# Kernel optimization log

Hardware: AMD Instinct MI355X
Metric: run time of the kernel (lower is better)

Reference implementation:

```python
"""Hybrid streaming-encoder residual block (DEPTH layers), chunk-causal.

Per layer (macaron layout, pre-RMSNorm, plain residual adds):
  h = h + 0.5 * SwiGLU_1(RMSNorm(h))
  h = h + W_out [ ChunkRelAttn(group A) || MultiScalePool(group B) ]   (parallel head groups,
        both fed by ONE combined input projection of RMSNorm(h))
  h = h + CrossAttn(RMSNorm(h), RMSNorm(mem))                          (4 heads, 256 memory tokens)
  h = h + 0.5 * SwiGLU_2(RMSNorm(h))
final RMSNorm.

Inputs:  x (BATCH, SEQ, D_MODEL) float32, mem (BATCH, 256, D_MODEL) float32, plus weights.
Output:  (BATCH, SEQ, D_MODEL).
"""
import jax, jax.numpy as jnp
from jax import lax

D_MODEL = 2048
BATCH = 16
SEQ = 2048
DEPTH = 1

CHUNK = 64
LEFT_CHUNKS = 8
BAND = (LEFT_CHUNKS + 1) * CHUNK

D_MIX = D_MODEL
D_ATTN = D_MIX // 2
ATTN_HEADS = 16
ATTN_HEAD_DIM = D_ATTN // ATTN_HEADS
REL_CLIP = 128
D_POOL = D_MIX - D_ATTN
POOL_WINDOWS = (2, 4, 8, 16)
N_POOL_GROUPS = len(POOL_WINDOWS)
POOL_GROUP_DIM = D_POOL // N_POOL_GROUPS
D_IN = 3 * D_ATTN + D_POOL

N_MEM = 256
CROSS_HEADS = 4
CROSS_HEAD_DIM = 128
D_CROSS = CROSS_HEADS * CROSS_HEAD_DIM

D_FF = ((8 * D_MODEL // 3) + 255) // 256 * 256
FFN_RES_WEIGHT = 0.5
EPS = 1e-6
NEG_INF = -1e30


def rmsnorm(x, g):
    xf = x.astype(jnp.float32)
    y = xf * lax.rsqrt(jnp.mean(xf * xf, axis=-1, keepdims=True) + EPS)
    return (y * g.astype(jnp.float32)).astype(x.dtype)


def swiglu(x, w_gate, w_up, w_down):
    return (jax.nn.silu(x @ w_gate) * (x @ w_up)) @ w_down


def chunk_rel_attention(q, k, v, rel_table):
    """q,k,v: (B, S, H, Dh). Each chunk of CHUNK queries attends to its own chunk and
    the LEFT_CHUNKS previous chunks (a BAND-long key band), plus a per-head learned bias
    indexed by the clipped relative distance (query pos - key pos)."""
    B, S, H, Dh = q.shape
    nc = S // CHUNK
    pad = LEFT_CHUNKS * CHUNK
    kp = jnp.pad(k, ((0, 0), (pad, 0), (0, 0), (0, 0)))
    vp = jnp.pad(v, ((0, 0), (pad, 0), (0, 0), (0, 0)))
    q_band = pad + jnp.arange(CHUNK)
    rel = q_band[:, None] - jnp.arange(BAND)[None, :]
    rel_idx = jnp.clip(rel, -REL_CLIP, REL_CLIP) + REL_CLIP
    bias = rel_table[:, rel_idx].astype(jnp.float32)
    scale = Dh ** -0.5
    qc = q.reshape(B, nc, CHUNK, H, Dh).transpose(1, 0, 2, 3, 4)

    def one_chunk(args):
        c, qb = args
        start = c * CHUNK
        kb = lax.dynamic_slice_in_dim(kp, start, BAND, axis=1)
        vb = lax.dynamic_slice_in_dim(vp, start, BAND, axis=1)
        s = jnp.einsum('bqhd,bkhd->bhqk', qb, kb).astype(jnp.float32) * scale + bias[None]
        valid = (start + jnp.arange(BAND)) >= pad
        s = jnp.where(valid[None, None, None, :], s, NEG_INF)
        p = jax.nn.softmax(s, axis=-1).astype(vb.dtype)
        return jnp.einsum('bhqk,bkhd->bqhd', p, vb)

    out = lax.map(one_chunk, (jnp.arange(nc), qc))
    return out.transpose(1, 0, 2, 3, 4).reshape(B, S, H * Dh)


def multiscale_pool(u, w_pool, pool_scale):
    """u: (B, S, D_POOL) split into N_POOL_GROUPS channel groups; group g takes the
    trailing mean over POOL_WINDOWS[g] frames (cumulative-sum form, fewer frames at the
    start) minus the frame itself, then a per-group linear map and per-channel scale."""
    B, S, _ = u.shape
    uf = u.astype(jnp.float32)
    cs = jnp.concatenate([jnp.zeros((B, 1, D_POOL), jnp.float32), jnp.cumsum(uf, axis=1)], axis=1)
    t = jnp.arange(S)
    diffs = []
    for g, w in enumerate(POOL_WINDOWS):
        lo = jnp.maximum(t + 1 - w, 0)
        count = (t + 1 - lo).astype(jnp.float32)
        csg = cs[..., g * POOL_GROUP_DIM:(g + 1) * POOL_GROUP_DIM]
        mean = (csg[:, 1:] - csg[:, lo]) / count[None, :, None]
        diffs.append(mean - uf[..., g * POOL_GROUP_DIM:(g + 1) * POOL_GROUP_DIM])
    d = jnp.stack(diffs, axis=2).astype(u.dtype)
    y = jnp.einsum('bsgc,gcd->bsgd', d, w_pool).reshape(B, S, D_POOL)
    return y * pool_scale


def memory_cross_attention(h, mem, w_cq, w_ckv, w_co):
    B, S, _ = h.shape
    q = (h @ w_cq).reshape(B, S, CROSS_HEADS, CROSS_HEAD_DIM)
    kv = mem @ w_ckv
    k = kv[..., :D_CROSS].reshape(B, N_MEM, CROSS_HEADS, CROSS_HEAD_DIM)
    v = kv[..., D_CROSS:].reshape(B, N_MEM, CROSS_HEADS, CROSS_HEAD_DIM)
    s = jnp.einsum('bshd,bmhd->bhsm', q, k).astype(jnp.float32) * (CROSS_HEAD_DIM ** -0.5)
    p = jax.nn.softmax(s, axis=-1).astype(v.dtype)
    o = jnp.einsum('bhsm,bmhd->bshd', p, v).reshape(B, S, D_CROSS)
    return o @ w_co


def setup_inputs(seed: int = 0) -> dict:
    key = jax.random.key(seed)
    ks = jax.random.split(key, 24)
    f32 = jnp.float32

    def w(k, shape, fan_in):
        return jax.random.normal(k, shape, f32) * (fan_in ** -0.5)

    def gain(k, shape):
        return 1.0 + 0.05 * jax.random.normal(k, shape, f32)

    L = DEPTH
    return {
        "x": jax.random.normal(ks[0], (BATCH, SEQ, D_MODEL), f32),
        "mem": jax.random.normal(ks[1], (BATCH, N_MEM, D_MODEL), f32),
        "ffn1_norm": gain(ks[2], (L, D_MODEL)),
        "ffn1_w_gate": w(ks[3], (L, D_MODEL, D_FF), D_MODEL),
        "ffn1_w_up": w(ks[4], (L, D_MODEL, D_FF), D_MODEL),
        "ffn1_w_down": w(ks[5], (L, D_FF, D_MODEL), D_FF),
        "mix_norm": gain(ks[6], (L, D_MODEL)),
        "w_in": w(ks[7], (L, D_MODEL, D_IN), D_MODEL),
        "rel_bias": 0.5 * jax.random.normal(ks[8], (L, ATTN_HEADS, 2 * REL_CLIP + 1), f32),
        "w_pool": w(ks[9], (L, N_POOL_GROUPS, POOL_GROUP_DIM, POOL_GROUP_DIM), POOL_GROUP_DIM),
        "pool_scale": gain(ks[10], (L, D_POOL)),
        "w_out": w(ks[11], (L, D_MIX, D_MODEL), D_MIX),
        "cross_norm": gain(ks[12], (L, D_MODEL)),
        "mem_norm": gain(ks[13], (L, D_MODEL)),
        "w_cq": w(ks[14], (L, D_MODEL, D_CROSS), D_MODEL),
        "w_ckv": w(ks[15], (L, D_MODEL, 2 * D_CROSS), D_MODEL),
        "w_co": w(ks[16], (L, D_CROSS, D_MODEL), D_CROSS),
        "ffn2_norm": gain(ks[17], (L, D_MODEL)),
        "ffn2_w_gate": w(ks[18], (L, D_MODEL, D_FF), D_MODEL),
        "ffn2_w_up": w(ks[19], (L, D_MODEL, D_FF), D_MODEL),
        "ffn2_w_down": w(ks[20], (L, D_FF, D_MODEL), D_FF),
        "final_norm": gain(ks[21], (D_MODEL,)),
    }


def reference(x, mem, ffn1_norm, ffn1_w_gate, ffn1_w_up, ffn1_w_down, mix_norm, w_in,
              rel_bias, w_pool, pool_scale, w_out, cross_norm, mem_norm, w_cq, w_ckv, w_co,
              ffn2_norm, ffn2_w_gate, ffn2_w_up, ffn2_w_down, final_norm):
    B, S, _ = x.shape
    h = x
    for l in range(DEPTH):
        h = h + FFN_RES_WEIGHT * swiglu(rmsnorm(h, ffn1_norm[l]), ffn1_w_gate[l], ffn1_w_up[l], ffn1_w_down[l])
        z = rmsnorm(h, mix_norm[l]) @ w_in[l]
        q = z[..., 0 * D_ATTN:1 * D_ATTN].reshape(B, S, ATTN_HEADS, ATTN_HEAD_DIM)
        k = z[..., 1 * D_ATTN:2 * D_ATTN].reshape(B, S, ATTN_HEADS, ATTN_HEAD_DIM)
        v = z[..., 2 * D_ATTN:3 * D_ATTN].reshape(B, S, ATTN_HEADS, ATTN_HEAD_DIM)
        u = z[..., 3 * D_ATTN:]
        y_attn = chunk_rel_attention(q, k, v, rel_bias[l])
        y_pool = multiscale_pool(u, w_pool[l], pool_scale[l])
        h = h + jnp.concatenate([y_attn, y_pool], axis=-1) @ w_out[l]
        h = h + memory_cross_attention(rmsnorm(h, cross_norm[l]), rmsnorm(mem, mem_norm[l]),
                                       w_cq[l], w_ckv[l], w_co[l])
        h = h + FFN_RES_WEIGHT * swiglu(rmsnorm(h, ffn2_norm[l]), ffn2_w_gate[l], ffn2_w_up[l], ffn2_w_down[l])
    return rmsnorm(h, final_norm)
```

## Files before the change

kernel.hip:

```cpp
#include <hip/hip_runtime.h>
#include <hip/hip_cooperative_groups.h>
#include <cstdio>
#include <cstdint>
namespace cg = cooperative_groups;

#define LAS __attribute__((address_space(3)))
typedef unsigned short bf16_t;
typedef short bf16x8 __attribute__((ext_vector_type(8)));
typedef float f32x4 __attribute__((ext_vector_type(4)));
typedef float f32x2 __attribute__((ext_vector_type(2)));
typedef unsigned u32x4 __attribute__((ext_vector_type(4)));
typedef unsigned u32x2 __attribute__((ext_vector_type(2)));

constexpr int BATCH = 16, SEQ = 2048, DM = 2048, MTOK = BATCH * SEQ;
constexpr int DFF = 5632, DIN = 4096, DATT = 1024, DPOOL = 1024, NMEM = 256, DCROSS = 512;
constexpr int NREL = 257;
constexpr float EPS = 1e-6f;
constexpr float LOG2E = 1.4426950408889634f;

constexpr size_t MiB = 1u << 20;
constexpr size_t WS_ROWSS = 0;
constexpr size_t WS_BAR = 896 * 1024, WS_BAR_BYTES = 16384;
constexpr size_t WS_WGU1 = 1 * MiB, WS_WD1 = 45 * MiB, WS_WIN = 67 * MiB, WS_WP = 83 * MiB, WS_WOUT = 84 * MiB, WS_WCQ = 92 * MiB,
                 WS_WCKV = 94 * MiB, WS_WCO = 98 * MiB, WS_WGU2 = 100 * MiB, WS_WD2 = 144 * MiB;
constexpr size_t WS_HB = 166 * MiB;
constexpr size_t WS_ACT = 294 * MiB;
constexpr size_t WS_Z = 294 * MiB;
constexpr size_t WS_VT = 550 * MiB;
constexpr size_t WS_Y = 646 * MiB;
constexpr size_t WS_CQ = 646 * MiB, WS_CO = 678 * MiB;
constexpr size_t WS_DP = 774 * MiB;
constexpr size_t WS_MEMN = 838 * MiB;
constexpr size_t WS_KC = 854 * MiB;
constexpr size_t WS_VCT = 858 * MiB;
constexpr size_t WS_KF = 862 * MiB;
constexpr size_t WS_END = 926 * MiB;

#ifndef REP_G1NULL
#define REP_G1NULL 0
#endif
#ifndef REP_SYNC
#define REP_SYNC 0
#endif
#ifndef REP_G2
#define REP_G2 0
#endif
#ifndef REP_G2NULL
#define REP_G2NULL 0
#endif
#ifndef REP_ATTC
#define REP_ATTC 0
#endif
#ifndef REP_P0
#define REP_P0 1
#endif
#ifndef REP_G1
#define REP_G1 1
#endif
#ifndef REP_ATT
#define REP_ATT 1
#endif
#ifndef REP_G3
#define REP_G3 1
#endif
constexpr int LDS_BYTES = 147456;

__device__ __forceinline__ unsigned cvt_pk_bf16(float lo, float hi) { unsigned r; asm volatile("v_cvt_pk_bf16_f32 %0, %1, %2" : "=v"(r) : "v"(lo), "v"(hi)); return r; }
__device__ __forceinline__ float bf_lo(unsigned w) { return __uint_as_float(w << 16); }
__device__ __forceinline__ float bf_hi(unsigned w) { return __uint_as_float(w & 0xffff0000u); }
__device__ __forceinline__ float wave_sum(float v) {
#pragma unroll
    for (int o = 1; o < 64; o <<= 1) v += __shfl_xor(v, o);
    return v;
}

namespace pg8 {
constexpr int BM = 256, BK = 64, HALF = 128, HTB = HALF * BK * 2, STAGE_BYTES = 8 * HTB, NXCD = 8;
__host__ __device__ __forceinline__ int lds_byte(int r, int c) { const int st = (r >> 4) * 2 + (c >> 5), rr = r & 15, cc = c & 31, ob = rr * 64 + cc * 2; return st * 1024 + (ob ^ (((ob >> 9) & 1) << 5)); }
__host__ __device__ __forceinline__ void stage_rc(int b, int& R, int& C) { const int st = b / 1024, sb = b % 1024, swz = sb ^ (((sb >> 9) & 1) << 5); R = (st >> 1) * 16 + swz / 64; C = (st & 1) * 32 + (swz % 64) / 2; }
__host__ __device__ __forceinline__ int perm32(int rho) { const int n = rho >> 4, i = rho & 15; return 8 * (i >> 2) + 4 * n + (i & 3); }

struct Unit { int pm, pn; };
struct Gemm { const bf16_t* A; const bf16_t* Bt; int lda, ldb, K, a_pn_step; };

struct StaticOrder {
    int nM, nN, nwg, G, c, WGM, rev;
    __device__ void init(int M, int N, int G_, int c_, int wgm = 8, int rev_ = 0) { nM = M / BM; nN = N / BM; nwg = nM * nN; G = G_; c = c_; WGM = wgm; rev = rev_; }
    __device__ bool next(int i, Unit& u) const {
        const int nr = (nwg + G - 1) / G; if (i >= nr) return false;
        long L = (long)(rev ? nr - 1 - i : i) * G + c;
        if (L >= nwg) { if (!rev) return false; L = (long)(nr - 2 - i) * G + c; if (i + 1 >= nr) return false; }
        int wgid = (int)L; { const int q = nwg / NXCD, r = nwg % NXCD, xcd = wgid % NXCD, off = wgid / NXCD; wgid = (xcd < r ? xcd * (q + 1) : r * (q + 1) + (xcd - r) * q) + off; }
        const int nig = WGM * nN, gid = wgid / nig, fm = gid * WGM, gsz = (nM - fm) < WGM ? (nM - fm) : WGM;
        u.pm = fm + ((wgid % nig) % gsz); u.pn = (wgid % nig) / gsz; return true;
    }
};

template <bool FM> struct EpiBf {
    bf16_t* O; int ldc; int col_off; const float* rowss; const float* colscale; int t_lo, t_hi, t_rows, t_cols; bf16_t* VT; int k_lo, k_hi; bf16_t* KF;
    __device__ __forceinline__ void operator()(const f32x4 (&acc)[2][2][4][2], const Unit& u, int wr, int wc, int fr, int fq) const {
        const int row0 = u.pm * BM + wr * 64 + fr, cl = wc * 32 + 8 * fq;
        const bool tr = (u.pn >= t_lo) && (u.pn < t_hi);
        const bool kfm = FM && (u.pn >= k_lo) && (u.pn < k_hi);
        f32x4 cs[2][2]; float rsv[8];
#pragma unroll
        for (int bj = 0; bj < 2; ++bj)
#pragma unroll
            for (int n = 0; n < 2; ++n) cs[bj][n] = colscale ? *(const f32x4*)(colscale + u.pn * BM + bj * HALF + cl + 4 * n) : (f32x4){1.f, 1.f, 1.f, 1.f};
#pragma unroll
        for (int i = 0; i < 8; ++i) rsv[i] = rowss ? rowss[row0 + (i >> 2) * HALF + (i & 3) * 16] : 0.f;
        asm volatile("" ::: "memory");
#pragma unroll
        for (int ai = 0; ai < 2; ++ai)
#pragma unroll
            for (int m = 0; m < 4; ++m) {
                const int row = row0 + ai * HALF + m * 16;
                const float rsc = rowss ? __builtin_amdgcn_rsqf(rsv[ai * 4 + m] * (1.0f / DM) + EPS) : 1.0f;
#pragma unroll
                for (int bj = 0; bj < 2; ++bj) {
                    const f32x4 v0 = acc[ai][bj][m][0] * rsc * cs[bj][0], v1 = acc[ai][bj][m][1] * rsc * cs[bj][1];
                    u32x4 w; w.x = cvt_pk_bf16(v0[0], v0[1]); w.y = cvt_pk_bf16(v0[2], v0[3]); w.z = cvt_pk_bf16(v1[0], v1[1]); w.w = cvt_pk_bf16(v1[2], v1[3]);
                    if (FM && (kfm || tr)) {
                        const int c = (u.pn - (kfm ? k_lo : t_lo)) * BM + bj * HALF + cl, hh = c >> 6, d = c & 63;
                        const int bb = row >> 11, s = row & (SEQ - 1), tile = s >> 6, k = s & 63;
                        const size_t tbase = ((size_t)((bb * 16 + hh) * 32 + tile)) * 4096;
                        if (kfm) {
                            const int kb = k >> 5, r = k & 31, mt = kb * 2 + ((r >> 2) & 1), fra = (r >> 3) * 4 + (r & 3), ks = d >> 5, fqa = (d >> 3) & 3;
                            *(u32x4*)(KF + tbase + ((mt * 2 + ks) * 64 + fqa * 16 + fra) * 8) = w;
                        } else {
                            const int dt = d >> 4, fra0 = d & 15, kb = k >> 5, fqa = (k & 31) >> 3, e8 = k & 7;
                            bf16_t* p = VT + tbase + ((dt * 2 + kb) * 64 + fqa * 16 + fra0) * 8 + e8;
                            p[0] = (bf16_t)(w.x & 0xffffu); p[8] = (bf16_t)(w.x >> 16); p[16] = (bf16_t)(w.y & 0xffffu); p[24] = (bf16_t)(w.y >> 16);
                            p[32] = (bf16_t)(w.z & 0xffffu); p[40] = (bf16_t)(w.z >> 16); p[48] = (bf16_t)(w.w & 0xffffu); p[56] = (bf16_t)(w.w >> 16);
                        }
                    } else if (!tr) { *(u32x4*)(O + (size_t)row * ldc + col_off + u.pn * BM + bj * HALF + cl) = w; }
                    else {
                        const int cv = (u.pn - t_lo) * BM + bj * HALF + cl, b = row / t_rows, s = row - b * t_rows;
                        bf16_t* p = VT + ((size_t)b * t_cols + cv) * t_rows + s;
                        p[0] = (bf16_t)(w.x & 0xffffu); p[(size_t)t_rows] = (bf16_t)(w.x >> 16); p[(size_t)2 * t_rows] = (bf16_t)(w.y & 0xffffu); p[(size_t)3 * t_rows] = (bf16_t)(w.y >> 16);
                        p[(size_t)4 * t_rows] = (bf16_t)(w.z & 0xffffu); p[(size_t)5 * t_rows] = (bf16_t)(w.z >> 16); p[(size_t)6 * t_rows] = (bf16_t)(w.w & 0xffffu); p[(size_t)7 * t_rows] = (bf16_t)(w.w >> 16);
                    }
                }
            }
    }
};
__device__ __forceinline__ float silu_mul(float g, float u) { return g * __builtin_amdgcn_rcpf(1.0f + __expf(-g)) * u; }
struct EpiSwiglu {
    bf16_t* O; int ldc; const float* rowss;
    __device__ __forceinline__ void operator()(const f32x4 (&acc)[2][2][4][2], const Unit& u, int wr, int wc, int fr, int fq) const {
        const int row0 = u.pm * BM + wr * 64 + fr, cl = wc * 32 + 8 * fq;
        float rsv[8];
#pragma unroll
        for (int i = 0; i < 8; ++i) rsv[i] = rowss[row0 + (i >> 2) * HALF + (i & 3) * 16];
        asm volatile("" ::: "memory");
#pragma unroll
        for (int ai = 0; ai < 2; ++ai)
#pragma unroll
            for (int m = 0; m < 4; ++m) {
                const int row = row0 + ai * HALF + m * 16;
                const float rsc = __builtin_amdgcn_rsqf(rsv[ai * 4 + m] * (1.0f / DM) + EPS);
                const f32x4 g0 = acc[ai][0][m][0] * rsc, g1 = acc[ai][0][m][1] * rsc, u0 = acc[ai][1][m][0] * rsc, u1 = acc[ai][1][m][1] * rsc;
                u32x4 w;
                w.x = cvt_pk_bf16(silu_mul(g0[0], u0[0]), silu_mul(g0[1], u0[1])); w.y = cvt_pk_bf16(silu_mul(g0[2], u0[2]), silu_mul(g0[3], u0[3]));
                w.z = cvt_pk_bf16(silu_mul(g1[0], u1[0]), silu_mul(g1[1], u1[1])); w.w = cvt_pk_bf16(silu_mul(g1[2], u1[2]), silu_mul(g1[3], u1[3]));
                *(u32x4*)(O + (size_t)row * ldc + u.pn * HALF + cl) = w;
            }
    }
};
template <bool F32IN> struct EpiRes {
    const float* hin_f; bf16_t* hb; float* rowss_out; float alpha;
    static constexpr int DEPTH = F32IN ? 2 : 4, NV = F32IN ? 4 : 2;
    __device__ __forceinline__ void ld(f32x4 (&hv)[4], size_t off) const {
        if (F32IN) { hv[0] = *(const f32x4*)(hin_f + off); hv[1] = *(const f32x4*)(hin_f + off + 4); hv[2] = *(const f32x4*)(hin_f + off + HALF); hv[3] = *(const f32x4*)(hin_f + off + HALF + 4); }
        else { hv[0] = __builtin_bit_cast(f32x4, *(const u32x4*)(hb + off)); hv[1] = __builtin_bit_cast(f32x4, *(const u32x4*)(hb + off + HALF)); }
    }
    __device__ __forceinline__ void operator()(const f32x4 (&acc)[2][2][4][2], const Unit& u, int wr, int wc, int fr, int fq) const {
        const int row0 = u.pm * BM + wr * 64 + fr, cl = u.pn * BM + wc * 32 + 8 * fq;
        f32x4 hv[DEPTH][4];
#pragma unroll
        for (int gi = 0; gi < DEPTH; ++gi) ld(hv[gi], (size_t)(row0 + (gi >> 2) * HALF + (gi & 3) * 16) * DM + cl);
#pragma unroll
// ... 74 lines not shown
    PG8_STAGE(PG8_SB(0, 0), cB, voffB); PG8_STAGE(PG8_SB(0, 1), cB + hstepB, voffB); PG8_STAGE_X(PG8_SA(0, 0), cA, voffA, AUX_A); PG8_STAGE_X(PG8_SA(0, 1), cA + hstepA, voffA, AUX_A);
    if (wr == 1) PG8_BAR;
    PG8_WAIT_V(2); PG8_BAR;
    PG8_STAGE(PG8_SB(1, 0), cB + kstep, voffB); PG8_STAGE_X(PG8_SA(1, 0), cA + kstep, voffA, AUX_A); PG8_STAGE(PG8_SB(1, 1), cB + hstepB + kstep, voffB);
    PG8_WAIT_V(6); PG8_BAR;
    for (;;) {
        const bool has_next = S.next(ui + 1, nxt);
        const char* nA = has_next ? (const char*)g.A + (size_t)nxt.pm * tstepA + (size_t)nxt.pn * g.a_pn_step : cA; const char* nB = has_next ? (const char*)g.Bt + (size_t)nxt.pn * tstepB : cB;
        for (int t = 0; t < nt; t += 2) {
            const bool last = (t == nt - 2);
            const char* a1 = cA + (size_t)(t + 1) * kstep;
            const char* a2 = last ? nA : cA + (size_t)(t + 2) * kstep; const char* b2 = last ? nB : cB + (size_t)(t + 2) * kstep;
            const char* a3 = a2 + kstep; const char* b3 = b2 + kstep;
            PG8_LDB(B0, 0, 0); PG8_LDB(B1, 0, 1); PG8_SCHED; PG8_LDA(At, 0, 0); PG8_STAGE_X(PG8_SA(1, 1), a1 + hstepA, voffA, AUX_A);
            PG8_WAIT_V(8); PG8_WAIT_L(0); PG8_BAR; PG8_MMA(0, 0, At, B0); PG8_MMA(0, 1, At, B1); PG8_BAR; PG8_SCHED;
            PG8_LDA(At, 0, 1); PG8_STAGE(PG8_SB(0, 0), b2, voffB); PG8_STAGE(PG8_SB(0, 1), b2 + hstepB, voffB); PG8_STAGE_X(PG8_SA(0, 0), a2, voffA, AUX_A);
            PG8_WAIT_V(8); PG8_WAIT_L(0); PG8_BAR; PG8_MMA(1, 0, At, B0); PG8_MMA(1, 1, At, B1); PG8_BAR; PG8_SCHED;
            PG8_LDB(B0, 1, 0); PG8_LDB(B1, 1, 1); PG8_SCHED; PG8_LDA(At, 1, 0); PG8_STAGE_X(PG8_SA(0, 1), a2 + hstepA, voffA, AUX_A);
            PG8_WAIT_V(8); PG8_WAIT_L(0); PG8_BAR; PG8_MMA(0, 0, At, B0); PG8_MMA(0, 1, At, B1); PG8_BAR; PG8_SCHED;
            PG8_LDA(At, 1, 1); PG8_STAGE(PG8_SB(1, 0), b3, voffB); PG8_STAGE(PG8_SB(1, 1), b3 + hstepB, voffB); PG8_STAGE_X(PG8_SA(1, 0), a3, voffA, AUX_A);
            PG8_WAIT_V(8); PG8_WAIT_L(0); PG8_BAR; PG8_MMA(1, 0, At, B0); PG8_MMA(1, 1, At, B1); PG8_BAR; PG8_SCHED;
        }
        if constexpr (ALIGN_EPI) { if (wr == 0) PG8_BAR; }
        E(acc, cur, wr, wc, fr, fq);
        if (!has_next) break;
#pragma unroll
        for (int a = 0; a < 2; ++a)
#pragma unroll
            for (int b = 0; b < 2; ++b)
#pragma unroll
                for (int m = 0; m < 4; ++m)
#pragma unroll
                    for (int n = 0; n < 2; ++n) acc[a][b][m][n] = (f32x4){0.f, 0.f, 0.f, 0.f};
        cur = nxt; cA = nA; cB = nB; ++ui;
        if constexpr (ALIGN_EPI) { if (wr == 1) PG8_BAR; }
    }
    PG8_WAIT_V(0);
    if constexpr (!ALIGN_EPI) { if (wr == 0) PG8_BAR; }
    PG8_BAR;
#undef PG8_SA
#undef PG8_SB
#undef PG8_STAGE
#undef PG8_STAGE_X
#undef PG8_LDA
#undef PG8_LDB
#undef PG8_MMA
#undef PG8_WAIT_V
#undef PG8_WAIT_L
#undef PG8_BAR
#undef PG8_SCHED
}
}

template <int DH, bool BIAS, int NT, bool PF, bool COAL = false>
__device__ __forceinline__ void attn_wave32(const bf16_t* __restrict__ Qp, int ldq, const bf16_t* __restrict__ Kp, int ldk, const bf16_t* __restrict__ Vp, int ldv,
                                            bf16_t* __restrict__ Op, int ldo, int ntiles, float sc, const LAS float* tab, int rel_base, int lane) {
    constexpr int KS = DH / 32, DT = DH / 16;
    asm volatile("" : "+v"(lane));
    const int fr = lane & 15, fq = lane >> 4;
    bf16x8 qf[NT][KS];
#pragma unroll
    for (int nt = 0; nt < NT; ++nt)
#pragma unroll
        for (int ks = 0; ks < KS; ++ks) qf[nt][ks] = *(const bf16x8*)(Qp + (size_t)(nt * 16 + fr) * ldq + ks * 32 + fq * 8);
    f32x4 o[DT][NT];
#pragma unroll
    for (int dt = 0; dt < DT; ++dt)
#pragma unroll
        for (int nt = 0; nt < NT; ++nt) o[dt][nt] = (f32x4){0.f, 0.f, 0.f, 0.f};
    float mrun[NT], lrun[NT];
#pragma unroll
    for (int nt = 0; nt < NT; ++nt) { mrun[nt] = -1e30f; lrun[nt] = 0.f; }
    const bf16_t* kbase = Kp + (size_t)(8 * (fr >> 2) + (fr & 3)) * ldk + fq * 8;
    const bf16_t* vbase = Vp + (size_t)fr * ldv + fq * 8;
    bf16x8 kf[4][KS], vfA[DT][2], vfB[DT][2];
#define ATT_LOADK(tt) do { _Pragma("unroll") for (int mt = 0; mt < 4; ++mt) _Pragma("unroll") for (int ks = 0; ks < KS; ++ks) \
        kf[mt][ks] = COAL ? *(const bf16x8*)(Kp + (size_t)(tt) * (64 * DH) + (mt * KS + ks) * 512 + lane * 8) \
                          : *(const bf16x8*)(kbase + (size_t)((tt) * 64 + (mt >> 1) * 32 + 4 * (mt & 1)) * ldk + ks * 32); } while (0)
#define ATT_LOADV(dst, tt) do { _Pragma("unroll") for (int dt = 0; dt < DT; ++dt) _Pragma("unroll") for (int kb = 0; kb < 2; ++kb) \
        dst[dt][kb] = COAL ? *(const bf16x8*)(Vp + (size_t)(tt) * (64 * DH) + (dt * 2 + kb) * 512 + lane * 8) \
                           : *(const bf16x8*)(vbase + (size_t)(dt * 16) * ldv + (tt) * 64 + kb * 32); } while (0)
#define ATT_BODY(t, vcur, vnext) do { \
        const int tn_ = ((t) + 1 < ntiles) ? (t) + 1 : (t); \
        if (PF) ATT_LOADV(vnext, tn_); else ATT_LOADK(t); \
        f32x4 s[4][NT]; \
        _Pragma("unroll") for (int mt = 0; mt < 4; ++mt) _Pragma("unroll") for (int nt = 0; nt < NT; ++nt) { s[mt][nt] = (f32x4){0.f, 0.f, 0.f, 0.f}; \
            _Pragma("unroll") for (int ks = 0; ks < KS; ++ks) s[mt][nt] = __builtin_amdgcn_mfma_f32_16x16x32_bf16(kf[mt][ks], qf[nt][ks], s[mt][nt], 0, 0, 0); } \
        if (PF) ATT_LOADK(tn_); \
        bf16x8 pf[NT][2]; \
          \
        const LAS float* tb_ = tab + (rel_base - 64 * (t) + fr - 8 * fq + 63 - 39); \
        _Pragma("unroll") for (int nt = 0; nt < NT; ++nt) { \
            float mloc = -1e30f; \
            _Pragma("unroll") for (int mt = 0; mt < 4; ++mt) _Pragma("unroll") for (int j = 0; j < 4; ++j) { \
                float v = s[mt][nt][j] * sc; \
                if (BIAS) v += tb_[39 + nt * 16 - ((mt >> 1) * 32 + 4 * (mt & 1) + j)]; \
                s[mt][nt][j] = v; mloc = fmaxf(mloc, v); } \
            mloc = fmaxf(mloc, __shfl_xor(mloc, 16)); mloc = fmaxf(mloc, __shfl_xor(mloc, 32)); \
            const float mnew = fmaxf(mrun[nt], mloc), alpha = __builtin_amdgcn_exp2f(mrun[nt] - mnew); \
            mrun[nt] = mnew; \
            float ls = 0.f; \
            _Pragma("unroll") for (int mt = 0; mt < 4; ++mt) _Pragma("unroll") for (int j = 0; j < 4; ++j) { const float p = __builtin_amdgcn_exp2f(s[mt][nt][j] - mnew); s[mt][nt][j] = p; ls += p; } \
            lrun[nt] = lrun[nt] * alpha + ls; \
            _Pragma("unroll") for (int dt = 0; dt < DT; ++dt) o[dt][nt] = o[dt][nt] * alpha; \
            _Pragma("unroll") for (int kb = 0; kb < 2; ++kb) { \
                u32x4 w; w.x = cvt_pk_bf16(s[2 * kb][nt][0], s[2 * kb][nt][1]); w.y = cvt_pk_bf16(s[2 * kb][nt][2], s[2 * kb][nt][3]); \
                w.z = cvt_pk_bf16(s[2 * kb + 1][nt][0], s[2 * kb + 1][nt][1]); w.w = cvt_pk_bf16(s[2 * kb + 1][nt][2], s[2 * kb + 1][nt][3]); \
                pf[nt][kb] = __builtin_bit_cast(bf16x8, w); } } \
        if (!PF) { asm volatile("" ::: "memory"); ATT_LOADV(vcur, t); } \
        _Pragma("unroll") for (int dt = 0; dt < DT; ++dt) _Pragma("unroll") for (int nt = 0; nt < NT; ++nt) _Pragma("unroll") for (int kb = 0; kb < 2; ++kb) \
            o[dt][nt] = __builtin_amdgcn_mfma_f32_16x16x32_bf16(vcur[dt][kb], pf[nt][kb], o[dt][nt], 0, 0, 0); \
    } while (0)
    if (PF) { ATT_LOADK(0); ATT_LOADV(vfA, 0);
#pragma nounroll
        for (int t = 0; t < ntiles; t += 2) {
            ATT_BODY(t, vfA, vfB);
            if (t + 1 < ntiles) ATT_BODY(t + 1, vfB, vfA);
        }
    } else {
#pragma nounroll
        for (int t = 0; t < ntiles; ++t) ATT_BODY(t, vfA, vfB);
    }
#undef ATT_BODY
#undef ATT_LOADK
#undef ATT_LOADV
#pragma unroll
    for (int nt = 0; nt < NT; ++nt) {
        float l = lrun[nt]; l += __shfl_xor(l, 16); l += __shfl_xor(l, 32);
        const float inv = 1.0f / l;
#pragma unroll
        for (int dt = 0; dt < DT; ++dt) {
            const f32x4 v = o[dt][nt] * inv; u32x2 w; w.x = cvt_pk_bf16(v[0], v[1]); w.y = cvt_pk_bf16(v[2], v[3]);
            *(u32x2*)(Op + (size_t)(nt * 16 + fr) * ldo + dt * 16 + 4 * fq) = w;
        }
    }
}

#define XB_TMO      128
#define XB_XCNT(j)  (256  + 64 * (j))
#define XB_XSUB(j)  (1280 + 64 * (j))
#define XB_XGEN(j)  (2304 + 64 * (j))
#define XB_TOP      3328
#define XB_TOPGEN   3392
#define XCD_BAR_WORDS 3456
#define XB_SPIN_CAP (1u << 22)
__device__ __forceinline__ unsigned xb_ld(unsigned* p)              { return __hip_atomic_load(p, __ATOMIC_RELAXED, __HIP_MEMORY_SCOPE_AGENT); }
__device__ __forceinline__ unsigned xb_add(unsigned* p, unsigned v) { return __hip_atomic_fetch_add(p, v, __ATOMIC_RELAXED, __HIP_MEMORY_SCOPE_AGENT); }
__device__ __forceinline__ unsigned xb_xcc_id() { return (unsigned)__builtin_amdgcn_s_getreg((3 << 11) | 20) & 0xFu; }
#define XB_SPIN(cond, bar) do { unsigned _sp = 0; while (cond) { __builtin_amdgcn_s_sleep(1); \
    if ((++_sp & 255u) == 0u) { if (xb_ld(&(bar)[XB_TMO])) break; if (_sp > XB_SPIN_CAP) { atomicAdd(&(bar)[XB_TMO], 1u); break; } } } } while (0)
struct XcdBarrier { unsigned* bar; unsigned x; volatile LAS unsigned* st; };
__device__ __forceinline__ XcdBarrier xcd_barrier_post(unsigned* bar, volatile LAS unsigned* st) {
    XcdBarrier b; b.bar = bar; b.x = xb_xcc_id(); b.st = st;
    if (threadIdx.x == 0) (void)xb_add(&bar[XB_XCNT(b.x)], 1u);
    return b;
}
__device__ __forceinline__ void xcd_barrier_complete(unsigned* bar, unsigned x, unsigned& nloc, unsigned& nx) {
    const unsigned G = gridDim.x * gridDim.y * gridDim.z;
    unsigned sum, cnt, mine, sp = 0u;
    for (;;) {
        sum = 0u; cnt = 0u; mine = 0u;
#pragma unroll
        for (unsigned j = 0; j < 16; ++j) { const unsigned c = xb_ld(&bar[XB_XCNT(j)]); sum += c; cnt += (c > 0u) ? 1u : 0u; mine = (j == x) ? c : mine; }
        if (sum == G) break;
        __builtin_amdgcn_s_sleep(1);
        if ((++sp & 255u) == 0u) { if (xb_ld(&bar[XB_TMO])) break; if (sp > XB_SPIN_CAP) { atomicAdd(&bar[XB_TMO], 1u); break; } }
    }
    nloc = mine > 0u ? mine : 1u; nx = cnt > 0u ? cnt : 1u;
}
__device__ __forceinline__ void xcd_barrier(const XcdBarrier& b) {
    asm volatile("s_waitcnt vmcnt(0)" ::: "memory");
// ... 37 lines not shown
    const int nblk = N / 32, kb = item / nblk, nb = item - kb * nblk, k0 = 64 * kb, n0 = 32 * nb;
#pragma unroll 8
    for (int i = 0; i < 32; ++i) { const int kk = 2 * i + (lane >> 5); const float gk = gain ? gain[k0 + kk] : 1.0f; scr[kk * 33 + (lane & 31)] = W[(size_t)(k0 + kk) * N + n0 + (lane & 31)] * gk; }
    asm volatile("s_waitcnt lgkmcnt(0)" ::: "memory");
    const int c = lane & 7;
    const int d0 = (mode == 0) ? (row_off + n0) : ((n0 >> 7) * 256 + (n0 & 127) + (mode == 2 ? 128 : 0));
#pragma unroll
    for (int j = 0; j < 4; ++j) { const int n = (lane >> 3) + 8 * j; const LAS float* s = scr + (8 * c) * 33 + n;
        u32x4 o; o.x = cvt_pk_bf16(s[0 * 33], s[1 * 33]); o.y = cvt_pk_bf16(s[2 * 33], s[3 * 33]); o.z = cvt_pk_bf16(s[4 * 33], s[5 * 33]); o.w = cvt_pk_bf16(s[6 * 33], s[7 * 33]);
        *(u32x4*)(WT + (size_t)(d0 + n) * K + k0 + 8 * c) = o; }
    asm volatile("s_waitcnt lgkmcnt(0)" ::: "memory");
}

#define rowss ((float*)(P.ws + WS_ROWSS))
#define Wgu1 ((bf16_t*)(P.ws + WS_WGU1))
#define Wd1 ((bf16_t*)(P.ws + WS_WD1))
#define Win ((bf16_t*)(P.ws + WS_WIN))
#define Wp ((bf16_t*)(P.ws + WS_WP))
#define Wout ((bf16_t*)(P.ws + WS_WOUT))
#define Wcq ((bf16_t*)(P.ws + WS_WCQ))
#define Wckv ((bf16_t*)(P.ws + WS_WCKV))
#define Wco ((bf16_t*)(P.ws + WS_WCO))
#define Wgu2 ((bf16_t*)(P.ws + WS_WGU2))
#define Wd2 ((bf16_t*)(P.ws + WS_WD2))
#define HB ((bf16_t*)(P.ws + WS_HB))
#define ACT ((bf16_t*)(P.ws + WS_ACT))
#define Z ((bf16_t*)(P.ws + WS_Z))
#define VT ((bf16_t*)(P.ws + WS_VT))
#define Y ((bf16_t*)(P.ws + WS_Y))
#define CQ ((bf16_t*)(P.ws + WS_CQ))
#define CO ((bf16_t*)(P.ws + WS_CO))
#define DP ((bf16_t*)(P.ws + WS_DP))
#define MEMN ((bf16_t*)(P.ws + WS_MEMN))
#define KC ((bf16_t*)(P.ws + WS_KC))
#define VCT ((bf16_t*)(P.ws + WS_VCT))
#define KF ((bf16_t*)(P.ws + WS_KF))
__global__ void __launch_bounds__(512, 2) fwd_megakernel(Params P) {
    extern __shared__ __attribute__((aligned(16))) unsigned char lds_raw[];
    cg::grid_group grid = cg::this_grid();
    LAS unsigned char* lds = (LAS unsigned char*)lds_raw;
    const int tid = threadIdx.x, lane = tid & 63, wave = __builtin_amdgcn_readfirstlane(tid >> 6);
    const int G = gridDim.x, bx = blockIdx.x;
    const int gw = bx * 8 + wave, NGW = G * 8;
    volatile LAS unsigned* bst = (volatile LAS unsigned*)(lds + 131072 + 64);
    if (tid < 2) bst[tid] = 0u;
    __syncthreads();
    const XcdBarrier xbar = xcd_barrier_post((unsigned*)(P.ws + WS_BAR), bst);
#ifndef WGM_RES
#define WGM_RES 8
#endif
#ifndef REV_DOWN
#define REV_DOWN 1
#endif
#define RUN_GEMM(EPI, gM, gN, gdesc, edesc) do { pg8::StaticOrder S_; S_.init((gM), (gN), G, bx, ((gN) == DM) ? WGM_RES : 8); pg8::gemm_phase<EPI>(lds, (gdesc), S_, (edesc)); } while (0)
#ifndef AUX_DOWN
#define AUX_DOWN 0
#endif
#define RUN_GEMM_NT(EPI, gM, gN, gdesc, edesc) do { pg8::StaticOrder S_; S_.init((gM), (gN), G, bx, ((gN) == DM) ? WGM_RES : 8, REV_DOWN); pg8::gemm_phase<EPI, true, AUX_DOWN>(lds, (gdesc), S_, (edesc)); } while (0)

    for (int rep_ = 0; rep_ < REP_P0; ++rep_) {
        LAS float* scr = (LAS float*)(lds + wave * 16384);
        constexpr int I_G = (DM / 64) * (DFF / 32), I_D = (DFF / 64) * (DM / 32), I_IN = (DM / 64) * (DIN / 32), I_P = (256 / 64) * (256 / 32), I_O = (DM / 64) * (DM / 32),
                      I_CQ = (DM / 64) * (DCROSS / 32), I_CKV = (DM / 64) * (2 * DCROSS / 32), I_CO = (DCROSS / 64) * (DM / 32);
        constexpr int NITEMS = 4 * I_G + 2 * I_D + I_IN + 4 * I_P + I_O + I_CQ + I_CKV + I_CO;
        for (int it = gw; it < NITEMS; it += NGW) {
            int r = it;
            if (r < I_G) { p0_transpose_item(P.ffn1_wg, DM, DFF, Wgu1, 1, 0, P.ffn1_norm, scr, r, lane); continue; } r -= I_G;
            if (r < I_G) { p0_transpose_item(P.ffn1_wu, DM, DFF, Wgu1, 2, 0, P.ffn1_norm, scr, r, lane); continue; } r -= I_G;
            if (r < I_D) { p0_transpose_item(P.ffn1_wd, DFF, DM, Wd1, 0, 0, nullptr, scr, r, lane); continue; } r -= I_D;
            if (r < I_G) { p0_transpose_item(P.ffn2_wg, DM, DFF, Wgu2, 1, 0, P.ffn2_norm, scr, r, lane); continue; } r -= I_G;
            if (r < I_G) { p0_transpose_item(P.ffn2_wu, DM, DFF, Wgu2, 2, 0, P.ffn2_norm, scr, r, lane); continue; } r -= I_G;
            if (r < I_D) { p0_transpose_item(P.ffn2_wd, DFF, DM, Wd2, 0, 0, nullptr, scr, r, lane); continue; } r -= I_D;
            if (r < I_IN) { p0_transpose_item(P.w_in, DM, DIN, Win, 0, 0, P.mix_norm, scr, r, lane); continue; } r -= I_IN;
            if (r < 4 * I_P) { const int gi = r / I_P; p0_transpose_item(P.w_pool + (size_t)gi * 65536, 256, 256, Wp, 0, gi * 256, nullptr, scr, r - gi * I_P, lane); continue; } r -= 4 * I_P;
            if (r < I_O) { p0_transpose_item(P.w_out, DM, DM, Wout, 0, 0, nullptr, scr, r, lane); continue; } r -= I_O;
            if (r < I_CQ) { p0_transpose_item(P.w_cq, DM, DCROSS, Wcq, 0, 0, P.cross_norm, scr, r, lane); continue; } r -= I_CQ;
            if (r < I_CKV) { p0_transpose_item(P.w_ckv, DM, 2 * DCROSS, Wckv, 0, 0, nullptr, scr, r, lane); continue; } r -= I_CKV;
            p0_transpose_item(P.w_co, DCROSS, DM, Wco, 0, 0, nullptr, scr, r, lane);
        }
        for (int i = bx * 512 + tid; i < 4 * MTOK; i += G * 512) rowss[MTOK + i] = 0.f;
        for (int m = gw; m < MTOK; m += NGW) {
            const f32x4* xr = (const f32x4*)(P.x + (size_t)m * DM) + lane; u32x2* o8 = (u32x2*)(HB + (size_t)m * DM) + lane; float s = 0.f;
#pragma unroll
            for (int j = 0; j < 8; ++j) { const f32x4 v = xr[64 * j]; s += (v[0] * v[0] + v[1] * v[1]) + (v[2] * v[2] + v[3] * v[3]); u32x2 w; w.x = cvt_pk_bf16(v[0], v[1]); w.y = cvt_pk_bf16(v[2], v[3]); o8[64 * j] = w; }
            s = wave_sum(s); if (lane == 0) rowss[m] = s;
        }
        for (int m = gw; m < BATCH * NMEM; m += NGW) {
            const f32x4* xr = (const f32x4*)(P.mem + (size_t)m * DM) + lane; const f32x4* gr = (const f32x4*)P.mem_norm + lane; u32x2* o8 = (u32x2*)(MEMN + (size_t)m * DM) + lane;
            f32x4 v[8]; float s = 0.f;
#pragma unroll
            for (int j = 0; j < 8; ++j) { v[j] = xr[64 * j]; s += (v[j][0] * v[j][0] + v[j][1] * v[j][1]) + (v[j][2] * v[j][2] + v[j][3] * v[j][3]); }
            const float rs = __builtin_amdgcn_rsqf(wave_sum(s) * (1.0f / DM) + EPS);
#pragma unroll
            for (int j = 0; j < 8; ++j) { const f32x4 gg = gr[64 * j]; const f32x4 y = v[j] * rs * gg; u32x2 w; w.x = cvt_pk_bf16(y[0], y[1]); w.y = cvt_pk_bf16(y[2], y[3]); o8[64 * j] = w; }
        }
    }
    grid.sync();
    for (int rep_ = 0; rep_ < REP_G1; ++rep_)
    RUN_GEMM(pg8::EpiSwiglu, MTOK, 2 * DFF, (pg8::Gemm{HB, Wgu1, DM, DM, DM, 0}), (pg8::EpiSwiglu{ACT, DFF, rowss}));
    for (int rep_ = 0; rep_ < REP_G1NULL; ++rep_)
    RUN_GEMM(pg8::EpiNull, MTOK, 2 * DFF, (pg8::Gemm{HB, Wgu1, DM, DM, DM, 0}), (pg8::EpiNull{}));
    for (int rep_ = 0; rep_ < REP_SYNC; ++rep_) grid.sync();
    RUN_GEMM(pg8::EpiBf<false>, BATCH * NMEM, 2 * DCROSS, (pg8::Gemm{MEMN, Wckv, DM, DM, DM, 0}), (pg8::EpiBf<false>{KC, DCROSS, 0, nullptr, nullptr, 2, 4, NMEM, DCROSS, VCT, 0, 0, nullptr}));
    xcd_barrier(xbar);
    for (int rep_ = 0; rep_ < REP_G2NULL; ++rep_)
    RUN_GEMM(pg8::EpiNull, MTOK, DM, (pg8::Gemm{ACT, Wd1, DFF, DFF, DFF, 0}), (pg8::EpiNull{}));
    for (int rep_ = 0; rep_ < REP_G2; ++rep_)
    RUN_GEMM(pg8::EpiRes<true>, MTOK, DM, (pg8::Gemm{ACT, Wd1, DFF, DFF, DFF, 0}), (pg8::EpiRes<true>{P.x, HB, nullptr, 0.5f}));
    RUN_GEMM_NT(pg8::EpiRes<true>, MTOK, DM, (pg8::Gemm{ACT, Wd1, DFF, DFF, DFF, 0}), (pg8::EpiRes<true>{P.x, HB, rowss + 1 * MTOK, 0.5f}));
    xcd_barrier(xbar);
    for (int rep_ = 0; rep_ < REP_G3; ++rep_)
    RUN_GEMM(pg8::EpiBf<true>, MTOK, DIN, (pg8::Gemm{HB, Win, DM, DM, DM, 0}), (pg8::EpiBf<true>{Z, DIN, 0, rowss + 1 * MTOK, nullptr, 8, 12, SEQ, DATT, VT, 4, 8, KF}));
    xcd_barrier(xbar);
    for (int rep_ = 0; rep_ < REP_ATT; ++rep_) {
        for (int task = gw; task < (MTOK / 64) * 4; task += NGW) {
            const int gi = task & 3, rt = task >> 2, sub = lane >> 5, cgi = lane & 31, w = 2 << gi;
            const int t0 = rt * 64 + sub * 32, tpos = t0 & (SEQ - 1);
            const bf16_t* up = Z + (size_t)t0 * DIN + 3 * DATT + gi * 256 + cgi * 8;
            bf16_t* dp = DP + (size_t)t0 * DPOOL + gi * 256 + cgi * 8;
            float sum[8];
#pragma unroll
            for (int e = 0; e < 8; ++e) sum[e] = 0.f;
            for (int i = 1; i < w; ++i) if (tpos - i >= 0) { const u32x4 v = *(const u32x4*)(up - (size_t)i * DIN);
                sum[0] += bf_lo(v.x); sum[1] += bf_hi(v.x); sum[2] += bf_lo(v.y); sum[3] += bf_hi(v.y); sum[4] += bf_lo(v.z); sum[5] += bf_hi(v.z); sum[6] += bf_lo(v.w); sum[7] += bf_hi(v.w); }
#pragma nounroll
            for (int r0 = 0; r0 < 32; r0 += 8) {
                u32x4 cv[8], ov[8];
#pragma unroll
                for (int j = 0; j < 8; ++j) cv[j] = *(const u32x4*)(up + (size_t)(r0 + j) * DIN);
#pragma unroll
                for (int j = 0; j < 8; ++j) { const int rr = r0 + j - w + 1; ov[j] = (tpos + rr >= 0) ? *(const u32x4*)(up + (ptrdiff_t)rr * DIN) : (u32x4){0u, 0u, 0u, 0u}; }
#pragma unroll
                for (int j = 0; j < 8; ++j) {
                    const u32x4 v = cv[j], q = ov[j];
                    const float cur[8] = {bf_lo(v.x), bf_hi(v.x), bf_lo(v.y), bf_hi(v.y), bf_lo(v.z), bf_hi(v.z), bf_lo(v.w), bf_hi(v.w)};
                    const float old[8] = {bf_lo(q.x), bf_hi(q.x), bf_lo(q.y), bf_hi(q.y), bf_lo(q.z), bf_hi(q.z), bf_lo(q.w), bf_hi(q.w)};
                    const int have = tpos + r0 + j + 1; const float inv = 1.0f / (float)(have < w ? have : w);
                    float d[8];
#pragma unroll
                    for (int e = 0; e < 8; ++e) { sum[e] += cur[e]; d[e] = sum[e] * inv - cur[e]; sum[e] -= old[e]; }
                    u32x4 o; o.x = cvt_pk_bf16(d[0], d[1]); o.y = cvt_pk_bf16(d[2], d[3]); o.z = cvt_pk_bf16(d[4], d[5]); o.w = cvt_pk_bf16(d[6], d[7]);
                    *(u32x4*)(dp + (size_t)(r0 + j) * DPOOL) = o;
                }
            }
        }
        LAS float* tab = (LAS float*)lds;
        for (int bh = bx; bh < BATCH * 16; bh += G) {
            const int b = bh >> 4, h = bh & 15;
            __syncthreads();
            for (int i = tid; i < 704; i += 512) { int rel = i - 63; rel = rel < -128 ? -128 : (rel > 128 ? 128 : rel); tab[i] = P.rel_bias[h * NREL + rel + 128] * LOG2E; }
            __syncthreads();
#pragma nounroll
            for (int i = 0; i < 8; ++i) {
                const int c = i * 4 + (wave >> 1), half = wave & 1, j0 = c < 8 ? 8 - c : 0, kstart = (c - 8 + j0) * 64;
                const size_t qrow = (size_t)b * SEQ + c * 64 + half * 32;
#ifndef NO_ATT5
                attn_wave32<64, true, 2, true, true>(Z + qrow * DIN + h * 64, DIN, KF + ((size_t)(b * 16 + h) * SEQ + kstart) * 64, 0,
                                      VT + ((size_t)(b * 16 + h) * SEQ + kstart) * 64, 0, Y + qrow * DM + h * 64, DM, 9 - j0, 0.125f * LOG2E, tab, half * 32 + (8 - j0) * 64, lane);
#endif
            }
        }
        __syncthreads();
    }
    xcd_barrier(xbar);
    RUN_GEMM(pg8::EpiBf<false>, MTOK, DPOOL, (pg8::Gemm{DP, Wp, DPOOL, 256, 256, 512}), (pg8::EpiBf<false>{Y, DM, DATT, nullptr, P.pool_scale, 0, 0, 1, 1, nullptr, 0, 0, nullptr}));
    xcd_barrier(xbar);
    RUN_GEMM(pg8::EpiRes<false>, MTOK, DM, (pg8::Gemm{Y, Wout, DM, DM, DM, 0}), (pg8::EpiRes<false>{nullptr, HB, rowss + 2 * MTOK, 1.0f}));
    xcd_barrier(xbar);
    RUN_GEMM(pg8::EpiBf<false>, MTOK, DCROSS, (pg8::Gemm{HB, Wcq, DM, DM, DM, 0}), (pg8::EpiBf<false>{CQ, DCROSS, 0, rowss + 2 * MTOK, nullptr, 0, 0, 1, 1, nullptr, 0, 0, nullptr}));
    xcd_barrier(xbar);
    {
        for (int it = bx; it < BATCH * 16; it += G) {
            const int b = it >> 4, sub = it & 15;
#pragma nounroll
            for (int r = 0; r < 4; ++r) {
                const int wu = r * 8 + wave, head = wu & 3, qblk = wu >> 2;
                const size_t qrow = (size_t)b * SEQ + sub * 128 + qblk * 16;
#ifndef NO_ATT9
                attn_wave32<128, false, 1, false>(CQ + qrow * DCROSS + head * 128, DCROSS, KC + (size_t)b * NMEM * DCROSS + head * 128, DCROSS,
                                        VCT + ((size_t)b * DCROSS + head * 128) * NMEM, NMEM, CO + qrow * DCROSS + head * 128, DCROSS, 4, 0.08838834764831845f * LOG2E, nullptr, 0, lane);
#endif
            }
        }
    }
    xcd_barrier(xbar);
    RUN_GEMM(pg8::EpiRes<false>, MTOK, DM, (pg8::Gemm{CO, Wco, DCROSS, DCROSS, DCROSS, 0}), (pg8::EpiRes<false>{nullptr, HB, rowss + 3 * MTOK, 1.0f}));
    xcd_barrier(xbar);
    RUN_GEMM(pg8::EpiSwiglu, MTOK, 2 * DFF, (pg8::Gemm{HB, Wgu2, DM, DM, DM, 0}), (pg8::EpiSwiglu{ACT, DFF, rowss + 3 * MTOK}));
    xcd_barrier(xbar);
    RUN_GEMM_NT(pg8::EpiRes<false>, MTOK, DM, (pg8::Gemm{ACT, Wd2, DFF, DFF, DFF, 0}), (pg8::EpiRes<false>{nullptr, HB, rowss + 4 * MTOK, 0.5f}));
    xcd_barrier(xbar);
    {
        const float* rs4 = rowss + 4 * MTOK;
        for (int m = gw; m < MTOK; m += NGW) {
            const u32x2* hr = (const u32x2*)(HB + (size_t)m * DM) + lane; f32x4* xr = (f32x4*)(P.out + (size_t)m * DM) + lane; const f32x4* gr = (const f32x4*)P.final_norm + lane;
            const float rs = __builtin_amdgcn_rsqf(rs4[m] * (1.0f / DM) + EPS);
#pragma unroll
            for (int j = 0; j < 8; ++j) { const u32x2 q = hr[64 * j]; const f32x4 v = (f32x4){bf_lo(q.x), bf_hi(q.x), bf_lo(q.y), bf_hi(q.y)}; xr[64 * j] = v * rs * gr[64 * j]; }
        }
    }
#undef RUN_GEMM
#undef RUN_GEMM_NT
}

extern "C" void kernel_launch(void* const* d_in, const int* in_sizes, int n_in, void* d_out, int out_size, void* d_ws, size_t ws_size, hipStream_t stream) {
    static int grid_blocks = 0;
    if (grid_blocks == 0) {
        if (n_in != 22 || in_sizes[0] != MTOK * DM || out_size != MTOK * DM || ws_size < WS_END) {
            fprintf(stderr, "kernel_launch: unexpected shapes (n_in %d, in0 %d, out %d, ws %zu)\n", n_in, n_in > 0 ? in_sizes[0] : -1, out_size, ws_size); grid_blocks = -1; return; }
        int dev = 0, cus = 0, per_cu = 0;
        hipGetDevice(&dev);
        hipDeviceGetAttribute(&cus, hipDeviceAttributeMultiprocessorCount, dev);
        if (hipFuncSetAttribute((const void*)fwd_megakernel, hipFuncAttributeMaxDynamicSharedMemorySize, LDS_BYTES) != hipSuccess) { fprintf(stderr, "kernel_launch: hipFuncSetAttribute failed\n"); grid_blocks = -1; return; }
        if (hipOccupancyMaxActiveBlocksPerMultiprocessor(&per_cu, (const void*)fwd_megakernel, 512, LDS_BYTES) != hipSuccess || per_cu < 1) { fprintf(stderr, "kernel_launch: occupancy query gave %d\n", per_cu); per_cu = 1; }
        (void)hipGetLastError();
        grid_blocks = cus * per_cu;
    }
    if (grid_blocks < 0) return;
    Params p{};
    const float* const* in = (const float* const*)d_in;
    p.x = in[0]; p.mem = in[1]; p.ffn1_norm = in[2]; p.ffn1_wg = in[3]; p.ffn1_wu = in[4]; p.ffn1_wd = in[5]; p.mix_norm = in[6]; p.w_in = in[7]; p.rel_bias = in[8];
    p.w_pool = in[9]; p.pool_scale = in[10]; p.w_out = in[11]; p.cross_norm = in[12]; p.mem_norm = in[13]; p.w_cq = in[14]; p.w_ckv = in[15]; p.w_co = in[16];
    p.ffn2_norm = in[17]; p.ffn2_wg = in[18]; p.ffn2_wu = in[19]; p.ffn2_wd = in[20]; p.final_norm = in[21];
    p.out = (float*)d_out; p.ws = (unsigned char*)d_ws;
    if (hipMemsetAsync((char*)d_ws + WS_BAR, 0, WS_BAR_BYTES, stream) != hipSuccess) { fprintf(stderr, "kernel_launch: memset of the barrier words failed\n"); return; }
    void* args[] = {&p};
    hipError_t e = hipLaunchCooperativeKernel((const void*)fwd_megakernel, dim3(grid_blocks), dim3(512), args, LDS_BYTES, stream);
    if (e != hipSuccess) fprintf(stderr, "cooperative launch failed: %s (grid %d)\n", hipGetErrorString(e), grid_blocks);
}
```

Before: 5.530 ms.

## Overlap memory KV projection with pool GEMM and pre-swizzle cross-attn K/V tiles

Moves the memory K/V projection out of the early phase and runs it concurrently with the pool-projection GEMM by splitting the workgroups: the first 64 take the small KV GEMM and the rest take the pool GEMM. The KV epilogue now writes K and V in the tiled fragment layout (generalised for head dim 128) used by the coalesced prefetch path, so cross-attention reads contiguous tiles. Cross-attention switches to the prefetching coalesced variant, with a new non-double-buffered V mode to keep register pressure down. The static split may leave the two groups unevenly loaded, and the removed early phase changes when the KV data becomes ready.

```diff
diff --git a/kernel.hip b/kernel.hip
--- a/kernel.hip
+++ b/kernel.hip
@@ -51,6 +51,9 @@
 #ifndef REP_ATTC
 #define REP_ATTC 0
 #endif
+#ifndef REP_XATT
+#define REP_XATT 1
+#endif
 #ifndef REP_P0
 #define REP_P0 1
 #endif
@@ -96,11 +99,13 @@
     }
 };
 
-template <bool FM> struct EpiBf {
+template <int FMD> struct EpiBf {
     bf16_t* O; int ldc; int col_off; const float* rowss; const float* colscale; int t_lo, t_hi, t_rows, t_cols; bf16_t* VT; int k_lo, k_hi; bf16_t* KF;
     __device__ __forceinline__ void operator()(const f32x4 (&acc)[2][2][4][2], const Unit& u, int wr, int wc, int fr, int fq) const {
         const int row0 = u.pm * BM + wr * 64 + fr, cl = wc * 32 + 8 * fq;
         const bool tr = (u.pn >= t_lo) && (u.pn < t_hi);
+        constexpr bool FM = FMD != 0;
+        constexpr int FDH = FM ? FMD : 64, FKS = FDH / 32, FROWS = (FMD == 128) ? NMEM : SEQ, FNH = (FMD == 128) ? 4 : 16, FTPB = FROWS / 64;
         const bool kfm = FM && (u.pn >= k_lo) && (u.pn < k_hi);
         f32x4 cs[2][2]; float rsv[8];
 #pragma unroll
@@ -121,12 +126,12 @@
                     const f32x4 v0 = acc[ai][bj][m][0] * rsc * cs[bj][0], v1 = acc[ai][bj][m][1] * rsc * cs[bj][1];
                     u32x4 w; w.x = cvt_pk_bf16(v0[0], v0[1]); w.y = cvt_pk_bf16(v0[2], v0[3]); w.z = cvt_pk_bf16(v1[0], v1[1]); w.w = cvt_pk_bf16(v1[2], v1[3]);
                     if (FM && (kfm || tr)) {
-                        const int c = (u.pn - (kfm ? k_lo : t_lo)) * BM + bj * HALF + cl, hh = c >> 6, d = c & 63;
-                        const int bb = row >> 11, s = row & (SEQ - 1), tile = s >> 6, k = s & 63;
-                        const size_t tbase = ((size_t)((bb * 16 + hh) * 32 + tile)) * 4096;
+                        const int c = (u.pn - (kfm ? k_lo : t_lo)) * BM + bj * HALF + cl, hh = c / FDH, d = c % FDH;
+                        const int bb = row / FROWS, s = row % FROWS, tile = s >> 6, k = s & 63;
+                        const size_t tbase = ((size_t)((bb * FNH + hh) * FTPB + tile)) * (64 * FDH);
                         if (kfm) {
                             const int kb = k >> 5, r = k & 31, mt = kb * 2 + ((r >> 2) & 1), fra = (r >> 3) * 4 + (r & 3), ks = d >> 5, fqa = (d >> 3) & 3;
-                            *(u32x4*)(KF + tbase + ((mt * 2 + ks) * 64 + fqa * 16 + fra) * 8) = w;
+                            *(u32x4*)(KF + tbase + ((mt * FKS + ks) * 64 + fqa * 16 + fra) * 8) = w;
                         } else {
                             const int dt = d >> 4, fra0 = d & 15, kb = k >> 5, fqa = (k & 31) >> 3, e8 = k & 7;
                             bf16_t* p = VT + tbase + ((dt * 2 + kb) * 64 + fqa * 16 + fra0) * 8 + e8;
@@ -307,7 +312,7 @@
 }
 }
 
-template <int DH, bool BIAS, int NT, bool PF, bool COAL = false>
+template <int DH, bool BIAS, int NT, bool PF, bool COAL = false, bool VDB = true>
 __device__ __forceinline__ void attn_wave32(const bf16_t* __restrict__ Qp, int ldq, const bf16_t* __restrict__ Kp, int ldk, const bf16_t* __restrict__ Vp, int ldv,
                                             bf16_t* __restrict__ Op, int ldo, int ntiles, float sc, const LAS float* tab, int rel_base, int lane) {
     constexpr int KS = DH / 32, DT = DH / 16;
@@ -337,7 +342,7 @@
                            : *(const bf16x8*)(vbase + (size_t)(dt * 16) * ldv + (tt) * 64 + kb * 32); } while (0)
 #define ATT_BODY(t, vcur, vnext) do { \
         const int tn_ = ((t) + 1 < ntiles) ? (t) + 1 : (t); \
-        if (PF) ATT_LOADV(vnext, tn_); else ATT_LOADK(t); \
+        if (PF && VDB) ATT_LOADV(vnext, tn_); else if (PF) ATT_LOADV(vcur, t); else ATT_LOADK(t); \
         f32x4 s[4][NT]; \
         _Pragma("unroll") for (int mt = 0; mt < 4; ++mt) _Pragma("unroll") for (int nt = 0; nt < NT; ++nt) { s[mt][nt] = (f32x4){0.f, 0.f, 0.f, 0.f}; \
             _Pragma("unroll") for (int ks = 0; ks < KS; ++ks) s[mt][nt] = __builtin_amdgcn_mfma_f32_16x16x32_bf16(kf[mt][ks], qf[nt][ks], s[mt][nt], 0, 0, 0); } \
@@ -366,12 +371,15 @@
         _Pragma("unroll") for (int dt = 0; dt < DT; ++dt) _Pragma("unroll") for (int nt = 0; nt < NT; ++nt) _Pragma("unroll") for (int kb = 0; kb < 2; ++kb) \
             o[dt][nt] = __builtin_amdgcn_mfma_f32_16x16x32_bf16(vcur[dt][kb], pf[nt][kb], o[dt][nt], 0, 0, 0); \
     } while (0)
-    if (PF) { ATT_LOADK(0); ATT_LOADV(vfA, 0);
+    if (PF && VDB) { ATT_LOADK(0); ATT_LOADV(vfA, 0);
 #pragma nounroll
         for (int t = 0; t < ntiles; t += 2) {
             ATT_BODY(t, vfA, vfB);
             if (t + 1 < ntiles) ATT_BODY(t + 1, vfB, vfA);
         }
+    } else if (PF) { ATT_LOADK(0);
+#pragma nounroll
+        for (int t = 0; t < ntiles; ++t) ATT_BODY(t, vfA, vfB);
     } else {
 #pragma nounroll
         for (int t = 0; t < ntiles; ++t) ATT_BODY(t, vfA, vfB);
@@ -515,7 +523,8 @@
 #ifndef REV_DOWN
 #define REV_DOWN 1
 #endif
-#define RUN_GEMM(EPI, gM, gN, gdesc, edesc) do { pg8::StaticOrder S_; S_.init((gM), (gN), G, bx, ((gN) == DM) ? WGM_RES : 8); pg8::gemm_phase<EPI>(lds, (gdesc), S_, (edesc)); } while (0)
+#define RUN_GEMM_ON(EPI, gM, gN, gdesc, edesc, G_, c_) do { pg8::StaticOrder S_; S_.init((gM), (gN), (G_), (c_), ((gN) == DM) ? WGM_RES : 8); pg8::gemm_phase<EPI>(lds, (gdesc), S_, (edesc)); } while (0)
+#define RUN_GEMM(EPI, gM, gN, gdesc, edesc) RUN_GEMM_ON(EPI, gM, gN, gdesc, edesc, G, bx)
 #ifndef AUX_DOWN
 #define AUX_DOWN 0
 #endif
@@ -564,7 +573,6 @@
     for (int rep_ = 0; rep_ < REP_G1NULL; ++rep_)
     RUN_GEMM(pg8::EpiNull, MTOK, 2 * DFF, (pg8::Gemm{HB, Wgu1, DM, DM, DM, 0}), (pg8::EpiNull{}));
     for (int rep_ = 0; rep_ < REP_SYNC; ++rep_) grid.sync();
-    RUN_GEMM(pg8::EpiBf<false>, BATCH * NMEM, 2 * DCROSS, (pg8::Gemm{MEMN, Wckv, DM, DM, DM, 0}), (pg8::EpiBf<false>{KC, DCROSS, 0, nullptr, nullptr, 2, 4, NMEM, DCROSS, VCT, 0, 0, nullptr}));
     xcd_barrier(xbar);
     for (int rep_ = 0; rep_ < REP_G2NULL; ++rep_)
     RUN_GEMM(pg8::EpiNull, MTOK, DM, (pg8::Gemm{ACT, Wd1, DFF, DFF, DFF, 0}), (pg8::EpiNull{}));
@@ -573,7 +581,7 @@
     RUN_GEMM_NT(pg8::EpiRes<true>, MTOK, DM, (pg8::Gemm{ACT, Wd1, DFF, DFF, DFF, 0}), (pg8::EpiRes<true>{P.x, HB, rowss + 1 * MTOK, 0.5f}));
     xcd_barrier(xbar);
     for (int rep_ = 0; rep_ < REP_G3; ++rep_)
-    RUN_GEMM(pg8::EpiBf<true>, MTOK, DIN, (pg8::Gemm{HB, Win, DM, DM, DM, 0}), (pg8::EpiBf<true>{Z, DIN, 0, rowss + 1 * MTOK, nullptr, 8, 12, SEQ, DATT, VT, 4, 8, KF}));
+    RUN_GEMM(pg8::EpiBf<64>, MTOK, DIN, (pg8::Gemm{HB, Win, DM, DM, DM, 0}), (pg8::EpiBf<64>{Z, DIN, 0, rowss + 1 * MTOK, nullptr, 8, 12, SEQ, DATT, VT, 4, 8, KF}));
     xcd_barrier(xbar);
     for (int rep_ = 0; rep_ < REP_ATT; ++rep_) {
         for (int task = gw; task < (MTOK / 64) * 4; task += NGW) {
@@ -626,13 +634,20 @@
         __syncthreads();
     }
     xcd_barrier(xbar);
-    RUN_GEMM(pg8::EpiBf<false>, MTOK, DPOOL, (pg8::Gemm{DP, Wp, DPOOL, 256, 256, 512}), (pg8::EpiBf<false>{Y, DM, DATT, nullptr, P.pool_scale, 0, 0, 1, 1, nullptr, 0, 0, nullptr}));
+    if (G >= 128 && bx < 64) {
+        RUN_GEMM_ON(pg8::EpiBf<128>, BATCH * NMEM, 2 * DCROSS, (pg8::Gemm{MEMN, Wckv, DM, DM, DM, 0}), (pg8::EpiBf<128>{KC, DCROSS, 0, nullptr, nullptr, 2, 4, NMEM, DCROSS, VCT, 0, 2, KC}), 64, bx);
+    } else if (G >= 128) {
+        RUN_GEMM_ON(pg8::EpiBf<0>, MTOK, DPOOL, (pg8::Gemm{DP, Wp, DPOOL, 256, 256, 512}), (pg8::EpiBf<0>{Y, DM, DATT, nullptr, P.pool_scale, 0, 0, 1, 1, nullptr, 0, 0, nullptr}), G - 64, bx - 64);
+    } else {
+        RUN_GEMM(pg8::EpiBf<128>, BATCH * NMEM, 2 * DCROSS, (pg8::Gemm{MEMN, Wckv, DM, DM, DM, 0}), (pg8::EpiBf<128>{KC, DCROSS, 0, nullptr, nullptr, 2, 4, NMEM, DCROSS, VCT, 0, 2, KC}));
+        RUN_GEMM(pg8::EpiBf<0>, MTOK, DPOOL, (pg8::Gemm{DP, Wp, DPOOL, 256, 256, 512}), (pg8::EpiBf<0>{Y, DM, DATT, nullptr, P.pool_scale, 0, 0, 1, 1, nullptr, 0, 0, nullptr}));
+    }
     xcd_barrier(xbar);
     RUN_GEMM(pg8::EpiRes<false>, MTOK, DM, (pg8::Gemm{Y, Wout, DM, DM, DM, 0}), (pg8::EpiRes<false>{nullptr, HB, rowss + 2 * MTOK, 1.0f}));
     xcd_barrier(xbar);
-    RUN_GEMM(pg8::EpiBf<false>, MTOK, DCROSS, (pg8::Gemm{HB, Wcq, DM, DM, DM, 0}), (pg8::EpiBf<false>{CQ, DCROSS, 0, rowss + 2 * MTOK, nullptr, 0, 0, 1, 1, nullptr, 0, 0, nullptr}));
-    xcd_barrier(xbar);
-    {
+    RUN_GEMM(pg8::EpiBf<0>, MTOK, DCROSS, (pg8::Gemm{HB, Wcq, DM, DM, DM, 0}), (pg8::EpiBf<0>{CQ, DCROSS, 0, rowss + 2 * MTOK, nullptr, 0, 0, 1, 1, nullptr, 0, 0, nullptr}));
+    xcd_barrier(xbar);
+    for (int rep_ = 0; rep_ < REP_XATT; ++rep_) {
         for (int it = bx; it < BATCH * 16; it += G) {
             const int b = it >> 4, sub = it & 15;
 #pragma nounroll
@@ -640,8 +655,8 @@
                 const int wu = r * 8 + wave, head = wu & 3, qblk = wu >> 2;
                 const size_t qrow = (size_t)b * SEQ + sub * 128 + qblk * 16;
 #ifndef NO_ATT9
-                attn_wave32<128, false, 1, false>(CQ + qrow * DCROSS + head * 128, DCROSS, KC + (size_t)b * NMEM * DCROSS + head * 128, DCROSS,
-                                        VCT + ((size_t)b * DCROSS + head * 128) * NMEM, NMEM, CO + qrow * DCROSS + head * 128, DCROSS, 4, 0.08838834764831845f * LOG2E, nullptr, 0, lane);
+                attn_wave32<128, false, 1, true, true, false>(CQ + qrow * DCROSS + head * 128, DCROSS, KC + (size_t)(b * 4 + head) * NMEM * 128, 0,
+                                        VCT + (size_t)(b * 4 + head) * NMEM * 128, 0, CO + qrow * DCROSS + head * 128, DCROSS, 4, 0.08838834764831845f * LOG2E, nullptr, 0, lane);
 #endif
             }
         }
@@ -663,6 +678,7 @@
         }
     }
 #undef RUN_GEMM
+#undef RUN_GEMM_ON
 #undef RUN_GEMM_NT
 }
 
```

Result: no change. 5.461 ms (-1.2%).
